# Performance work log

Measured on AMD Instinct MI355X. Metric: run time of the kernel, lower is better.

Reference implementation:

```python
import jax
import jax.numpy as jnp
from jax import lax
import numpy as np

D_MODEL = 1024
BATCH = 4
SEQ = 4096
DEPTH = 1

GLA_HEADS = 4
GLA_DK = D_MODEL // (2 * GLA_HEADS)
GLA_DV = D_MODEL // GLA_HEADS
GLA_LOWRANK = 16
GLA_TAU = 16.0
GLA_CHUNK = 16

ATTN_GROUPS = ((128, 1), (512, 4), (2048, 16))
ATTN_HEADS_PER_GROUP = 4
ATTN_HEAD_DIM = 64
ATTN_HEADS = ATTN_HEADS_PER_GROUP * len(ATTN_GROUPS)
ROPE_THETA = 10000.0

D_FF = 2816
CONV_WIDTH = 3
EPS = 1e-6

GLA_QK_WIDTH = GLA_HEADS * GLA_DK
GLA_V_WIDTH = GLA_HEADS * GLA_DV
ATTN_WIDTH = ATTN_HEADS * ATTN_HEAD_DIM
ATTN_OUT_WIDTH = ATTN_HEADS_PER_GROUP * ATTN_HEAD_DIM
IN_WIDTHS = (GLA_QK_WIDTH, GLA_QK_WIDTH, GLA_V_WIDTH, GLA_V_WIDTH, GLA_LOWRANK,
             ATTN_WIDTH, ATTN_WIDTH, ATTN_WIDTH, D_MODEL, D_MODEL)
D_IN = sum(IN_WIDTHS)


def rmsnorm(x, w):
    xf = x.astype(jnp.float32)
    y = xf * lax.rsqrt(jnp.mean(xf * xf, axis=-1, keepdims=True) + EPS)
    return (y * w.astype(jnp.float32)).astype(x.dtype)


def rotary(t, positions):
    half = t.shape[-1] // 2
    inv_freq = ROPE_THETA ** (-jnp.arange(half, dtype=jnp.float32) / half)
    ang = positions.astype(jnp.float32)[..., None] * inv_freq
    cos = jnp.cos(ang)[:, :, None, :]
    sin = jnp.sin(ang)[:, :, None, :]
    tf = t.astype(jnp.float32)
    t1, t2 = tf[..., :half], tf[..., half:]
    return jnp.concatenate([t1 * cos - t2 * sin, t2 * cos + t1 * sin], axis=-1).astype(t.dtype)


def gla_chunked(q, k, v, log_a):
    B, S, H, dk = q.shape
    dv = v.shape[-1]
    C = GLA_CHUNK
    N = S // C

    def chunks(t):
        return t.astype(jnp.float32).reshape(B, N, C, H, -1).transpose(0, 3, 1, 2, 4)

    qc = chunks(q) * (dk ** -0.5)
    kc, vc, lac = chunks(k), chunks(v), chunks(log_a)
    b = jnp.cumsum(lac, axis=3)
    b_last = b[:, :, :, -1:, :]
    qg = qc * jnp.exp(b)
    kg = kc * jnp.exp(-b)
    kd = kc * jnp.exp(b_last - b)

    causal = jnp.tril(jnp.ones((C, C), dtype=bool))
    attn = jnp.where(causal, jnp.einsum('bhnid,bhnjd->bhnij', qg, kg), 0.0)
    o_intra = jnp.einsum('bhnij,bhnjv->bhniv', attn, vc)

    def step(state, xs):
        qg_n, kd_n, v_n, dec_n = xs
        o_n = jnp.einsum('bhcd,bhdv->bhcv', qg_n, state)
        state = dec_n[..., None] * state + jnp.einsum('bhcd,bhcv->bhdv', kd_n, v_n)
        return state, o_n

    xs = (qg.transpose(2, 0, 1, 3, 4), kd.transpose(2, 0, 1, 3, 4), vc.transpose(2, 0, 1, 3, 4),
          jnp.exp(b_last[:, :, :, 0, :]).transpose(2, 0, 1, 3))
    state0 = jnp.zeros((B, H, dk, dv), jnp.float32)
    _, o_inter = lax.scan(step, state0, xs)
    o = o_intra + o_inter.transpose(1, 2, 0, 3, 4)
    return o.transpose(0, 2, 3, 1, 4).reshape(B, S, H, dv)


def dilated_group_attention(q, k, v, window, dilation):
    B, S, H, Dh = q.shape
    r = dilation
    L = S // r
    blk = window // dilation
    nblk = -(-L // blk)
    Lp = nblk * blk

    def to_sub(t):
        t = t.reshape(B, L, r, H, Dh).transpose(0, 2, 3, 1, 4)
        t = jnp.pad(t, ((0, 0), (0, 0), (0, 0), (0, Lp - L), (0, 0)))
        return t.reshape(B, r, H, nblk, blk, Dh)

    def with_prev(t):
        prev = jnp.pad(t, ((0, 0), (0, 0), (0, 0), (1, 0), (0, 0), (0, 0)))[:, :, :, :-1]
        return jnp.concatenate([prev, t], axis=-2)

    qb = to_sub(q)
    kc = with_prev(to_sub(k))
    vc = with_prev(to_sub(v))
    s = jnp.einsum('brhnid,brhnjd->brhnij', qb, kc).astype(jnp.float32) * (Dh ** -0.5)
    i_idx = jnp.arange(blk)[:, None]
    j_idx = jnp.arange(2 * blk)[None, :]
    dist = i_idx + blk - j_idx
    band = (dist >= 0) & (dist <= blk)
    n_idx = jnp.arange(nblk)[:, None, None]
    valid = band[None] & ((n_idx > 0) | (j_idx >= blk)[None])
    s = jnp.where(valid, s, -jnp.inf)
    m = jnp.max(s, axis=-1, keepdims=True)
    p = jnp.exp(s - m)
    denom = jnp.sum(p, axis=-1, keepdims=True)
    o = jnp.einsum('brhnij,brhnjd->brhnid', p, vc.astype(jnp.float32)) / denom
    lse = (m + jnp.log(denom))[..., 0]
    o = o.reshape(B, r, H, Lp, Dh)[:, :, :, :L].transpose(0, 3, 1, 2, 4).reshape(B, S, H, Dh)
    lse = lse.reshape(B, r, H, Lp)[..., :L].transpose(0, 3, 1, 2).reshape(B, S, H)
    return o, lse


def dilated_attention(aq, ak, av, positions):
    B, S, _ = aq.shape
    q = rotary(aq.reshape(B, S, ATTN_HEADS, ATTN_HEAD_DIM), positions)
    k = rotary(ak.reshape(B, S, ATTN_HEADS, ATTN_HEAD_DIM), positions)
    v = av.reshape(B, S, ATTN_HEADS, ATTN_HEAD_DIM)
    outs, lses = [], []
    for g, (window, dilation) in enumerate(ATTN_GROUPS):
        sl = slice(g * ATTN_HEADS_PER_GROUP, (g + 1) * ATTN_HEADS_PER_GROUP)
        o_g, lse_g = dilated_group_attention(q[:, :, sl], k[:, :, sl], v[:, :, sl], window, dilation)
        outs.append(o_g)
        lses.append(lse_g)
    wts = jax.nn.softmax(jnp.stack(lses, axis=0), axis=0)
    o = jnp.sum(wts[..., None] * jnp.stack(outs, axis=0), axis=0)
    return o.reshape(B, S, ATTN_OUT_WIDTH).astype(aq.dtype)


def causal_conv_ffn_hidden(h, w_up, conv_w, conv_b):
    S = h.shape[1]
    u = h @ w_up
    up = jnp.pad(u, ((0, 0), (CONV_WIDTH - 1, 0), (0, 0)))
    u = conv_b + sum(conv_w[i] * up[:, i:i + S] for i in range(CONV_WIDTH))
    value, gate = jnp.split(u, 2, axis=-1)
    return jax.nn.gelu(gate, approximate=False) * value


def setup_inputs(seed: int = 0) -> dict:
    key = jax.random.key(seed)
    ks = jax.random.split(key, 20)
    f32 = jnp.float32

    def nrm(k, shape, scale):
        return jax.random.normal(k, shape, f32) * scale

    def gain(k, shape):
        return 1.0 + 0.02 * jax.random.normal(k, shape, f32)

    L = DEPTH
    x = nrm(ks[0], (BATCH, SEQ, D_MODEL), 1.0)
    c = nrm(ks[1], (BATCH, D_MODEL), 1.0)
    positions = (jax.random.randint(ks[2], (BATCH, 1), 0, 1024, dtype=jnp.int32)
                 + jnp.arange(SEQ, dtype=jnp.int32)[None, :])
    return {
        'x': x,
        'c': c,
        'positions': positions,
        'ada_w': nrm(ks[3], (L, D_MODEL, 6 * D_MODEL), D_MODEL ** -0.5),
        'ada_b': nrm(ks[4], (L, 6 * D_MODEL), 0.02),
        'norm1_w': gain(ks[5], (L, D_MODEL)),
        'w_in': nrm(ks[6], (L, D_MODEL, D_IN), D_MODEL ** -0.5),
        'gla_gate_w2': nrm(ks[7], (L, GLA_LOWRANK, GLA_QK_WIDTH), GLA_LOWRANK ** -0.5),
        'gla_gate_b': nrm(ks[8], (L, GLA_QK_WIDTH), 0.1),
        'gla_norm_w': gain(ks[9], (L, GLA_DV)),
        'w_gla_branch': nrm(ks[10], (L, GLA_V_WIDTH, D_MODEL), GLA_V_WIDTH ** -0.5),
        'w_attn_branch': nrm(ks[11], (L, ATTN_OUT_WIDTH, D_MODEL), ATTN_OUT_WIDTH ** -0.5),
        'w_out': nrm(ks[12], (L, D_MODEL, D_MODEL), D_MODEL ** -0.5),
        'norm2_w': gain(ks[13], (L, D_MODEL)),
        'w_up': nrm(ks[14], (L, D_MODEL, 2 * D_FF), D_MODEL ** -0.5),
        'conv_w': nrm(ks[15], (L, CONV_WIDTH, 2 * D_FF), CONV_WIDTH ** -0.5),
        'conv_b': nrm(ks[16], (L, 2 * D_FF), 0.01),
        'w_down': nrm(ks[17], (L, D_FF, D_MODEL), D_FF ** -0.5),
        'final_norm_w': gain(ks[18], (D_MODEL,)),
    }


def reference(x, c, positions, ada_w, ada_b, norm1_w, w_in, gla_gate_w2, gla_gate_b, gla_norm_w,
              w_gla_branch, w_attn_branch, w_out, norm2_w, w_up, conv_w, conv_b, w_down, final_norm_w):
    B, S, _ = x.shape
    split_at = np.cumsum(IN_WIDTHS)[:-1].tolist()
    for layer in range(DEPTH):
        mod = jax.nn.silu(c) @ ada_w[layer] + ada_b[layer]
        shift1, scale1, gate1, shift2, scale2, gate2 = jnp.split(mod[:, None, :], 6, axis=-1)

        h = rmsnorm(x, norm1_w[layer]) * (1 + scale1) + shift1
        gq, gk, gv, gr, g_lr, aq, ak, av, merge_a, merge_b = jnp.split(h @ w_in[layer], split_at, axis=-1)

        log_a = jax.nn.log_sigmoid((g_lr @ gla_gate_w2[layer] + gla_gate_b[layer]).astype(jnp.float32)) / GLA_TAU
        o_gla = gla_chunked(gq.reshape(B, S, GLA_HEADS, GLA_DK), gk.reshape(B, S, GLA_HEADS, GLA_DK),
                            gv.reshape(B, S, GLA_HEADS, GLA_DV), log_a.reshape(B, S, GLA_HEADS, GLA_DK))
        o_gla = rmsnorm(o_gla.astype(x.dtype), gla_norm_w[layer]).reshape(B, S, GLA_V_WIDTH) * jax.nn.silu(gr)
        y_gla = o_gla @ w_gla_branch[layer]

        y_attn = dilated_attention(aq, ak, av, positions) @ w_attn_branch[layer]

        mixed = jax.nn.sigmoid(merge_a) * y_gla + jax.nn.sigmoid(merge_b) * y_attn
        x = x + gate1 * (mixed @ w_out[layer])

        h2 = rmsnorm(x, norm2_w[layer]) * (1 + scale2) + shift2
        hidden = causal_conv_ffn_hidden(h2, w_up[layer], conv_w[layer], conv_b[layer])
        x = x + gate2 * (hidden @ w_down[layer])
    return rmsnorm(x, final_norm_w)
```

## Files before the change

kernel.hip:

```cpp
#include <hip/hip_runtime.h>
#include <hip/hip_cooperative_groups.h>
#include <cstdio>
#include <cstdint>
namespace cg = cooperative_groups;


#define LAS __attribute__((address_space(3)))
typedef unsigned short bf16_t;
typedef short bf16x8 __attribute__((ext_vector_type(8)));
typedef float f32x4 __attribute__((ext_vector_type(4)));
typedef float f32x2 __attribute__((ext_vector_type(2)));
typedef unsigned u32x4 __attribute__((ext_vector_type(4)));
typedef unsigned u32x2 __attribute__((ext_vector_type(2)));

constexpr int NB = 4, SEQ = 4096, DM = 1024, NT = NB * SEQ;
constexpr int DIN = 7440, NMAIN = 5376, NGATE = 2048;
constexpr int C_GQ = 0, C_GK = 512, C_GV = 1024, C_GR = 2048, C_AQ = 3072, C_AK = 3840, C_AV = 4608;
constexpr int DFF = 2816, NUP = 5632;
constexpr float EPS = 1e-6f;

constexpr size_t KiB = 1024, MiB = 1024 * 1024;
constexpr size_t WS_MOD = 256 * KiB;
constexpr size_t WS_WLR = 512 * KiB;
constexpr size_t WS_SSQ = 768 * KiB;
// ... 190 lines not shown
#define XB_XGEN(j)  (2304 + 64 * (j))
#define XB_TOP      3328
#define XB_TOPGEN   3392
#define XCD_BAR_WORDS 3456
#define XB_SPIN_CAP (1u << 18)
__device__ __forceinline__ unsigned xb_ld(unsigned* p)              { return __hip_atomic_load(p, __ATOMIC_RELAXED, __HIP_MEMORY_SCOPE_AGENT); }
__device__ __forceinline__ unsigned xb_add(unsigned* p, unsigned v) { return __hip_atomic_fetch_add(p, v, __ATOMIC_RELAXED, __HIP_MEMORY_SCOPE_AGENT); }
__device__ __forceinline__ unsigned xb_xcc_id() { return (unsigned)__builtin_amdgcn_s_getreg((3 << 11) | 20) & 0xFu; }
#define XB_SPIN(cond, bar) do { unsigned _sp = 0; while (cond) { __builtin_amdgcn_s_sleep(1); \
    if ((++_sp & 255u) == 0u) { if (xb_ld(&(bar)[XB_TMO])) break; if (_sp > XB_SPIN_CAP) { atomicAdd(&(bar)[XB_TMO], 1u); break; } } } } while (0)
struct XcdBarrier { unsigned* bar; unsigned x; volatile LAS unsigned* st; };
__device__ __forceinline__ XcdBarrier xcd_barrier_post(unsigned* bar, volatile LAS unsigned* st) {
    XcdBarrier b; b.bar = bar; b.x = xb_xcc_id(); b.st = st;
    if (threadIdx.x == 0) (void)xb_add(&bar[XB_XCNT(b.x)], 1u);
    return b;
}
__device__ __forceinline__ void xcd_barrier_complete(unsigned* bar, unsigned x, unsigned& nloc, unsigned& nx) {
    const unsigned G = gridDim.x * gridDim.y * gridDim.z;
    unsigned sum, cnt, mine, sp = 0u;
    for (;;) {
        sum = 0u; cnt = 0u; mine = 0u;
#pragma unroll
        for (unsigned j = 0; j < 16; ++j) { const unsigned c = xb_ld(&bar[XB_XCNT(j)]); sum += c; cnt += (c > 0u) ? 1u : 0u; mine = (j == x) ? c : mine; }
        if (sum == G) break;
        __builtin_amdgcn_s_sleep(1);
        if ((++sp & 255u) == 0u) { if (xb_ld(&bar[XB_TMO])) break; if (sp > XB_SPIN_CAP) { atomicAdd(&bar[XB_TMO], 1u); break; } }
    }
    nloc = mine > 0u ? mine : 1u; nx = cnt > 0u ? cnt : 1u;
}
__device__ __forceinline__ void xcd_barrier(const XcdBarrier& b) {
    asm volatile("s_waitcnt vmcnt(0)" ::: "memory");
    __syncthreads();
    if (threadIdx.x == 0) {
        unsigned* bar = b.bar;
        __builtin_amdgcn_s_waitcnt(0);
        unsigned nloc = b.st[0], nx = b.st[1];
        if (nloc == 0u) { xcd_barrier_complete(bar, b.x, nloc, nx); b.st[0] = nloc; b.st[1] = nx; }
        const unsigned old = xb_add(&bar[XB_XSUB(b.x)], 1u);
        const unsigned gen = old / nloc;
        if (old + 1u == (gen + 1u) * nloc) {
            __builtin_amdgcn_fence(__ATOMIC_RELEASE, "agent");
            asm volatile("s_waitcnt vmcnt(0)" ::: "memory");
            const unsigned og = xb_add(&bar[XB_TOP], 1u);
            const unsigned tg = og / nx;
            if (og + 1u == (tg + 1u) * nx) xb_add(&bar[XB_TOPGEN], 1u);
            else XB_SPIN(xb_ld(&bar[XB_TOPGEN]) == tg, bar);
            __builtin_amdgcn_fence(__ATOMIC_ACQUIRE, "agent");
            xb_add(&bar[XB_XGEN(b.x)], 1u);
            asm volatile("s_waitcnt vmcnt(0)" ::: "memory");
        } else {
            XB_SPIN(xb_ld(&bar[XB_XGEN(b.x)]) == gen, bar);
            __builtin_amdgcn_fence(__ATOMIC_ACQUIRE, "agent");
            asm volatile("s_waitcnt vmcnt(0)" ::: "memory");
        }
    }
    __syncthreads();
}

struct Args {
    const float* x; const float* c; const int* positions; const float* ada_w; const float* ada_b; const float* norm1_w; const float* w_in;
    const float* gate_w2; const float* gate_b; const float* gla_norm_w; const float* w_gla; const float* w_attn; const float* w_out; const float* norm2_w;
    const float* w_up; const float* conv_w; const float* conv_b; const float* w_down; const float* final_w;
    float* out; unsigned char* ws;
};

typedef const __attribute__((address_space(4))) Args* KArgs;
__device__ __forceinline__ KArgs kargs() { KArgs p = (KArgs)__builtin_amdgcn_kernarg_segment_ptr(); asm volatile("" : "+s"(p)); return p; }

struct Ctx { int tid, lane, wave, gtid, nthr, gw, ngw; LAS unsigned char* lds; };

__device__ __forceinline__ Ctx make_ctx(unsigned char* lds_raw) {
    Ctx X; int t = threadIdx.x; asm volatile("" : "+v"(t)); X.tid = t; X.lane = X.tid & 63; X.wave = __builtin_amdgcn_readfirstlane(X.tid >> 6);
    X.gtid = blockIdx.x * 512 + X.tid; X.nthr = gridDim.x * 512; X.gw = blockIdx.x * 8 + X.wave; X.ngw = gridDim.x * 8; X.lds = (LAS unsigned char*)lds_raw; return X; }

template <int ID, class F> __device__ __forceinline__ void run_gemm(const Ctx& X, const pg8::Gemm g, const F& f) {
    pg8::StaticOrder S; S.init(g.M, g.N, (int)gridDim.x, (int)blockIdx.x);
    pg8::EpiRow8<F> E{f};
    pg8::gemm_phase<pg8::EpiRow8<F>, true>(X.lds, g, S, E);
}

struct FStoreProj { bf16_t* O; const f32x2* rope;
    __device__ __forceinline__ void operator()(int row, int col, f32x4 v0, f32x4 v1) const {
        if (col >= C_AQ && col < C_AV) { const int g8 = ((col - C_AQ) & 63) >> 3; const f32x4* rp = (const f32x4*)(rope + (size_t)row * 32 + 4 * g8); const f32x4 r0 = rp[0], r1 = rp[1];
            const f32x4 cs = {r0[0], r0[2], r1[0], r1[2]}, sn = {r0[1], r0[3], r1[1], r1[3]}; const float sc = col < C_AK ? 0.125f : 1.0f;
            const f32x4 a0 = (v0 * cs - v1 * sn) * sc, a1 = (v1 * cs + v0 * sn) * sc; v0 = a0; v1 = a1; }
        u32x4 w; w.x = pk2(v0[0], v0[1]); w.y = pk2(v0[2], v0[3]); w.z = pk2(v1[0], v1[1]); w.w = pk2(v1[2], v1[3]);
        *(u32x4*)(O + (size_t)row * NMAIN + col) = w; } };
struct FSigmoidSplit { bf16_t* GA; bf16_t* GB;
    __device__ __forceinline__ void operator()(int row, int col, f32x4 v0, f32x4 v1) const {
        u32x4 w; w.x = pk2(sigmoidf_(v0[0]), sigmoidf_(v0[1])); w.y = pk2(sigmoidf_(v0[2]), sigmoidf_(v0[3])); w.z = pk2(sigmoidf_(v1[0]), sigmoidf_(v1[1])); w.w = pk2(sigmoidf_(v1[2]), sigmoidf_(v1[3]));
        if (col < 1024) *(u32x4*)(GA + (size_t)row * DM + col) = w; else *(u32x4*)(GB + (size_t)row * NMAIN + (col - 1024)) = w; } };
__device__ __forceinline__ f32x2 gelu_pk(f32x2 v) {
    const f32x2 av = __builtin_elementwise_abs(v), d = av * 0.2316418882f + 1.0f;
    f32x2 t; t.x = __builtin_amdgcn_rcpf(d.x); t.y = __builtin_amdgcn_rcpf(d.y);
    f32x2 q = t * 0.5307027145f + (-0.7265760135f); q = q * t + 0.7107068705f; q = q * t + (-0.142248368f); q = q * t + 0.127414796f; q = q * t;
    const f32x2 s = (v * v) * (-0.72134752044f);
    f32x2 e; e.x = __builtin_amdgcn_exp2f(s.x); e.y = __builtin_amdgcn_exp2f(s.y);
    const f32x2 m = av * (q * e);
    f32x2 o; o.x = fmaxf(v.x, 0.f) - m.x; o.y = fmaxf(v.y, 0.f) - m.y; return o;
}
__device__ __forceinline__ f32x4 dpp_shr1(f32x4 x) {
    f32x4 r;
#pragma unroll
    for (int j = 0; j < 4; ++j) r[j] = __int_as_float(__builtin_amdgcn_update_dpp(0, __float_as_int(x[j]), 0x111, 0xf, 0xf, false));
    return r;
}
struct EpiConvGeglu {
    static constexpr bool PERM = true, AFTER_DRAIN = false, MIDHOOK = false;
    bf16_t* hidden; const float* conv_w; const float* conv_b;
    template <bool EDGE> __device__ __forceinline__ void body(const f32x4 (&acc)[2][2][4][2], const pg8::Unit& u, int wr, int wc, int fr, int fq) const {
        const int tw0 = 252 * u.pm - 2 + 126 * wr;
        const int chb = 128 * u.pn + 32 * wc + 8 * fq;
#pragma unroll
        for (int n = 0; n < 2; ++n) {
            const int ch = chb + 4 * n;
            const f32x4 wv0 = *(const f32x4*)(conv_w + ch), wv1 = *(const f32x4*)(conv_w + NUP + ch), wv2 = *(const f32x4*)(conv_w + 2 * NUP + ch), bv = *(const f32x4*)(conv_b + ch);
            const f32x4 wg0 = *(const f32x4*)(conv_w + DFF + ch), wg1 = *(const f32x4*)(conv_w + NUP + DFF + ch), wg2 = *(const f32x4*)(conv_w + 2 * NUP + DFF + ch), bg = *(const f32x4*)(conv_b + DFF + ch);
            const f32x4 v7 = dpp_shr1(acc[1][0][3][n]), v6 = dpp_shr1(acc[1][0][2][n]), g7 = dpp_shr1(acc[1][1][3][n]), g6 = dpp_shr1(acc[1][1][2][n]);
#pragma unroll
            for (int k = 0; k < 8; ++k) {
                const int ai = k >> 2, m = k & 3, lr = 8 * fr + k, tau = tw0 + lr, sp = tau & 4095;
                const f32x4 cv = acc[ai][0][m][n], cg = acc[ai][1][m][n];
                const f32x4 p1v = k >= 1 ? acc[(k >= 1 ? k - 1 : 0) >> 2][0][(k >= 1 ? k - 1 : 0) & 3][n] : v7;
                const f32x4 p1g = k >= 1 ? acc[(k >= 1 ? k - 1 : 0) >> 2][1][(k >= 1 ? k - 1 : 0) & 3][n] : g7;
                const f32x4 p2v = k >= 2 ? acc[(k >= 2 ? k - 2 : 0) >> 2][0][(k >= 2 ? k - 2 : 0) & 3][n] : (k == 1 ? v7 : v6);
                const f32x4 p2g = k >= 2 ? acc[(k >= 2 ? k - 2 : 0) >> 2][1][(k >= 2 ? k - 2 : 0) & 3][n] : (k == 1 ? g7 : g6);
                f32x4 val, gat;
                if (EDGE) { const float m1 = sp >= 1 ? 1.f : 0.f, m2 = sp >= 2 ? 1.f : 0.f;
                    val = bv + wv2 * cv + (wv1 * m1) * p1v + (wv0 * m2) * p2v; gat = bg + wg2 * cg + (wg1 * m1) * p1g + (wg0 * m2) * p2g; }
                else { val = bv + wv2 * cv + wv1 * p1v + wv0 * p2v; gat = bg + wg2 * cg + wg1 * p1g + wg0 * p2g; }
                const f32x2 g01 = gelu_pk((f32x2){gat[0], gat[1]}), g23 = gelu_pk((f32x2){gat[2], gat[3]});
                u32x2 w; w.x = pk2(g01.x * val[0], g01.y * val[1]); w.y = pk2(g23.x * val[2], g23.y * val[3]);
                if (lr >= 2 && tau < NT) *(u32x2*)((char*)hidden + (unsigned)(tau * DFF + ch) * 2u) = w;
            }
            asm volatile("" ::: "memory");
        }
    }
    __device__ __forceinline__ void operator()(const f32x4 (&acc)[2][2][4][2], const pg8::Unit& u, int wr, int wc, int fr, int fq) const {
        const int tw0 = 252 * u.pm - 2 + 126 * wr;
        const bool edge = (tw0 <= 1) || ((tw0 & 4095) < 2) || (((tw0 + 127) >> 12) != (tw0 >> 12));
        if (edge) body<true>(acc, u, wr, wc, fr, fq); else body<false>(acc, u, wr, wc, fr, fq);
    }
};

struct EpiMixed2 {
    static constexpr bool PERM = true, AFTER_DRAIN = false, MIDHOOK = true;
    const bf16_t* gA; const bf16_t* gB; bf16_t* O;
    __device__ __forceinline__ void mid(f32x4 (&acc)[2][2][4][2], const pg8::Unit& u, int wr, int wc, int fr, int fq) const {
        const int row0 = u.pm * 256 + wr * 64 + fr, col0 = u.pn * 256 + wc * 32 + 8 * fq;
#pragma unroll
        for (int ai = 0; ai < 2; ++ai)
#pragma unroll
            for (int m = 0; m < 4; ++m) { const int row = row0 + ai * 128 + m * 16;
#pragma unroll
                for (int bj = 0; bj < 2; ++bj) { const int col = col0 + bj * 128;
                    const u32x4 aw = *(const u32x4*)((const char*)gA + (unsigned)(row * DM + col) * 2u), bw = *(const u32x4*)((const char*)gB + (unsigned)(row * NMAIN + col) * 2u);
                    f32x4 r0, r1;
                    r0[0] = lo16(bw.x) * __builtin_amdgcn_rcpf(fmaxf(lo16(aw.x), 1e-20f)); r0[1] = hi16(bw.x) * __builtin_amdgcn_rcpf(fmaxf(hi16(aw.x), 1e-20f));
                    r0[2] = lo16(bw.y) * __builtin_amdgcn_rcpf(fmaxf(lo16(aw.y), 1e-20f)); r0[3] = hi16(bw.y) * __builtin_amdgcn_rcpf(fmaxf(hi16(aw.y), 1e-20f));
                    r1[0] = lo16(bw.z) * __builtin_amdgcn_rcpf(fmaxf(lo16(aw.z), 1e-20f)); r1[1] = hi16(bw.z) * __builtin_amdgcn_rcpf(fmaxf(hi16(aw.z), 1e-20f));
                    r1[2] = lo16(bw.w) * __builtin_amdgcn_rcpf(fmaxf(lo16(aw.w), 1e-20f)); r1[3] = hi16(bw.w) * __builtin_amdgcn_rcpf(fmaxf(hi16(aw.w), 1e-20f));
                    acc[ai][bj][m][0] *= r0; acc[ai][bj][m][1] *= r1;
                    asm volatile("" ::: "memory"); } }
    }
    __device__ __forceinline__ void operator()(const f32x4 (&acc)[2][2][4][2], const pg8::Unit& u, int wr, int wc, int fr, int fq) const {
        const int row0 = u.pm * 256 + wr * 64 + fr, col0 = u.pn * 256 + wc * 32 + 8 * fq;
#pragma unroll
// ... 174 lines not shown
      for (int idx = X.gtid; idx < NT * 32; idx += X.nthr) { const int t = idx >> 5, i = idx & 31;
          const double rev = (double)a->positions[t] * INVF_REV[i]; const float fr = (float)(rev - floor(rev));
          rope[idx] = (f32x2){__builtin_amdgcn_cosf(fr), __builtin_amdgcn_sinf(fr)}; } }
}

template <int MODE> __device__ __forceinline__ void norm_pass(const Ctx& X, KArgs a, const float* xin, bf16_t* hout, float* fout) {
    unsigned char* ws = a->ws;
    const float* modp = (const float*)(ws + WS_MODP); float* mod = (float*)(ws + WS_MOD);
    if (MODE == 0) { for (int idx = X.gtid; idx < 4 * 6144; idx += X.nthr) { const int b = idx / 6144, j = idx % 6144; float s = a->ada_b[j];
            float pv[32];
#pragma unroll
            for (int kc = 0; kc < 32; ++kc) pv[kc] = modp[(size_t)(kc * 4 + b) * 6144 + j];
#pragma unroll
            for (int kc = 0; kc < 32; ++kc) s += pv[kc];
            mod[idx] = s; } }
    LAS float* gs = (LAS float*)X.lds;
    LAS bf16_t* hs = (LAS bf16_t*)(X.lds + 8192);
    for (int rt = blockIdx.x; rt < NT / 64; rt += gridDim.x) {
        const int row0 = rt * 64, b = row0 >> 12;
        __syncthreads();
        for (int idx = X.tid; idx < DM; idx += 512) {
            float g, s;
            if (MODE == 0) { float sc = a->ada_b[1024 + idx], sh = a->ada_b[idx];
                float pa[32], pb[32];
#pragma unroll
                for (int kc = 0; kc < 32; ++kc) { pa[kc] = modp[(size_t)(kc * 4 + b) * 6144 + 1024 + idx]; pb[kc] = modp[(size_t)(kc * 4 + b) * 6144 + idx]; }
#pragma unroll
                for (int kc = 0; kc < 32; ++kc) { sc += pa[kc]; sh += pb[kc]; }
                g = a->norm1_w[idx] * (1.0f + sc); s = sh; }
            else if (MODE == 1) { g = a->norm2_w[idx] * (1.0f + mod[b * 6144 + 4096 + idx]); s = mod[b * 6144 + 3072 + idx]; }
            else { g = a->final_w[idx]; s = 0.f; }
            gs[idx] = g; gs[1024 + idx] = s;
        }
        __syncthreads();
#pragma unroll 1
        for (int rb = 0; rb < 8; rb += 4) {
            f32x4 v[4][4];
#pragma unroll
            for (int r = 0; r < 4; ++r) { const f32x4* xr = (const f32x4*)(xin + (size_t)(row0 + X.wave * 8 + rb + r) * DM) + X.lane;
#pragma unroll
                for (int j = 0; j < 4; ++j) v[r][j] = __builtin_nontemporal_load(xr + 64 * j); }
#pragma unroll
            for (int r = 0; r < 4; ++r) {
                const int lr = X.wave * 8 + rb + r, row = row0 + lr;
                float ss = 0.f;
#pragma unroll
                for (int j = 0; j < 4; ++j) ss += (v[r][j][0] * v[r][j][0] + v[r][j][1] * v[r][j][1]) + (v[r][j][2] * v[r][j][2] + v[r][j][3] * v[r][j][3]);
                const float rstd = 1.0f / sqrtf(wave_sum(ss) * (1.0f / DM) + EPS);
#pragma unroll
                for (int j = 0; j < 4; ++j) { const int k = 4 * X.lane + 256 * j;
                    const f32x4 g = *(const LAS f32x4*)(gs + k), sft = *(const LAS f32x4*)(gs + 1024 + k);
                    const f32x4 y = v[r][j] * rstd * g + sft;
                    if (MODE == 2) { *((f32x4*)(fout + (size_t)row * DM) + X.lane + 64 * j) = y; }
                    else { u32x2 w; w.x = pk2(y[0], y[1]); w.y = pk2(y[2], y[3]);
                        *(u32x2*)(hout + (size_t)row * DM + k) = w;
                        if (MODE == 0) *(LAS u32x2*)(hs + lr * 1032 + k) = w; } }
            }
        }
        if (MODE == 0) {
            __syncthreads();
            const bf16_t* wlr = (const bf16_t*)(ws + WS_WLR);
            const int mt = X.wave & 3, kh = X.wave >> 2, fr = X.lane & 15, fq = X.lane >> 4;
            f32x4 acc = {0.f, 0.f, 0.f, 0.f};
#pragma unroll 4
            for (int ks = 0; ks < 16; ++ks) { const int k0 = kh * 512 + ks * 32 + 8 * fq;
                const bf16x8 av = *(const LAS bf16x8*)(hs + (16 * mt + fr) * 1032 + k0);
                const bf16x8 bv = *(const bf16x8*)(wlr + fr * 1024 + k0);
                acc = __builtin_amdgcn_mfma_f32_16x16x32_bf16(av, bv, acc, 0, 0, 0); }
            LAS f32x4* red = (LAS f32x4*)X.lds;
            if (kh == 1) red[mt * 64 + X.lane] = acc;
            __syncthreads();
            if (kh == 0) { const f32x4 o = acc + red[mt * 64 + X.lane]; float* glr = (float*)(ws + WS_GLR);
#pragma unroll
                for (int e = 0; e < 4; ++e) glr[(size_t)(row0 + 16 * mt + 4 * fq + e) * 16 + fr] = o[e]; }
        }
    }
}

constexpr int QP = 72, VP = 264;
__device__ __forceinline__ void attn_mfma(const Ctx& X, KArgs a, int dry = 0) {
    bf16_t* proj = (bf16_t*)(a->ws + WS_BIG); const f32x2* rope = (const f32x2*)(a->ws + WS_ROPE); float* lse = (float*)(a->ws + WS_LSE);
    LAS bf16_t* Qs = (LAS bf16_t*)X.lds; LAS bf16_t* Ks = (LAS bf16_t*)(X.lds + 128 * QP * 2); LAS bf16_t* Vt = (LAS bf16_t*)(X.lds + 384 * QP * 2);
    const int fr = X.lane & 15, fq = X.lane >> 4, w = X.wave, i0 = 16 * w;
    for (int unit = blockIdx.x; unit < 1536; unit += gridDim.x) {
        const int b = unit / 384, rem = unit % 384, h = rem >> 5, pn = rem & 31, g = h >> 2, hg = h & 3;
        const int r = (g == 0) ? 1 : (g == 1 ? 4 : 16), nblk = 32 / r, p = pn / nblk, n = pn % nblk;
        const int tb = b * SEQ + p;
        __syncthreads();
        { const int i = X.tid >> 2, c = X.tid & 3; const int t = tb + (128 * n + i) * r; const bf16_t* src = proj + (size_t)t * NMAIN + C_AQ + h * 64 + 16 * c;
          *(LAS u32x4*)(Qs + i * QP + 16 * c) = *(const u32x4*)src; *(LAS u32x4*)(Qs + i * QP + 16 * c + 8) = *(const u32x4*)(src + 8); }
#pragma unroll
        for (int q = 0; q < 2; ++q) { const int idx = X.tid + 512 * q, j = idx >> 2, c = idx & 3; int m = 128 * (n - 1) + j; m = m < 0 ? 0 : m; const int t = tb + m * r;
            const bf16_t* src = proj + (size_t)t * NMAIN + C_AK + h * 64 + 16 * c;
            *(LAS u32x4*)(Ks + j * QP + 16 * c) = *(const u32x4*)src; *(LAS u32x4*)(Ks + j * QP + 16 * c + 8) = *(const u32x4*)(src + 8); }
#pragma unroll
        for (int q = 0; q < 4; ++q) { const int idx = X.tid + 512 * q, j = idx & 255, c = idx >> 8; int m = 128 * (n - 1) + j; m = m < 0 ? 0 : m; const int t = tb + m * r;
            const u32x4 wv = *(const u32x4*)(proj + (size_t)t * NMAIN + C_AV + h * 64 + 8 * c);
            LAS bf16_t* vp = Vt + (8 * c) * VP + j;
            vp[0 * VP] = (bf16_t)(wv.x & 0xffff); vp[1 * VP] = (bf16_t)(wv.x >> 16); vp[2 * VP] = (bf16_t)(wv.y & 0xffff); vp[3 * VP] = (bf16_t)(wv.y >> 16);
            vp[4 * VP] = (bf16_t)(wv.z & 0xffff); vp[5 * VP] = (bf16_t)(wv.z >> 16); vp[6 * VP] = (bf16_t)(wv.w & 0xffff); vp[7 * VP] = (bf16_t)(wv.w >> 16); }
        __syncthreads();
        bf16x8 bq[2];
#pragma unroll
        for (int ks = 0; ks < 2; ++ks) bq[ks] = *(const LAS bf16x8*)(Qs + (i0 + fr) * QP + 32 * ks + 8 * fq);
        f32x4 sc[9];
#pragma unroll
        for (int q = 0; q < 9; ++q) { sc[q] = (f32x4){0.f, 0.f, 0.f, 0.f};
#pragma unroll
            for (int ks = 0; ks < 2; ++ks) { const bf16x8 ak = *(const LAS bf16x8*)(Ks + (16 * (w + q) + fr) * QP + 32 * ks + 8 * fq); sc[q] = __builtin_amdgcn_mfma_f32_16x16x32_bf16(ak, bq[ks], sc[q], 0, 0, 0); } }
        const int iq = i0 + fr;
        float mx = -INFINITY;
#pragma unroll
        for (int q = 0; q < 9; ++q)
#pragma unroll
            for (int e = 0; e < 4; ++e) { const int j = 16 * (w + q) + 4 * fq + e, dist = iq + 128 - j; const bool valid = (dist >= 0) && (dist <= 128) && (n > 0 || j >= 128);
                sc[q][e] = valid ? sc[q][e] : -INFINITY; mx = fmaxf(mx, sc[q][e]); }
        mx = fmaxf(mx, __shfl_xor(mx, 16)); mx = fmaxf(mx, __shfl_xor(mx, 32));
        float l = 0.f;
#pragma unroll
        for (int q = 0; q < 9; ++q)
#pragma unroll
            for (int e = 0; e < 4; ++e) { sc[q][e] = __expf(sc[q][e] - mx); l += sc[q][e]; }
        l += __shfl_xor(l, 16); l += __shfl_xor(l, 32);
        f32x4 o[4];
#pragma unroll
        for (int dt = 0; dt < 4; ++dt) o[dt] = (f32x4){0.f, 0.f, 0.f, 0.f};
#pragma unroll
        for (int c = 0; c < 5; ++c) { const int jtA = w + 2 * c; int jtB = w + 2 * c + 1; jtB = jtB > 15 ? 15 : jtB;
            const f32x4 pa = sc[2 * c]; const f32x4 pb = (2 * c + 1 <= 8) ? sc[(2 * c + 1 <= 8) ? 2 * c + 1 : 8] : (f32x4){0.f, 0.f, 0.f, 0.f};
            u32x4 pw; pw.x = pk2(pa[0], pa[1]); pw.y = pk2(pa[2], pa[3]); pw.z = pk2(pb[0], pb[1]); pw.w = pk2(pb[2], pb[3]);
            const bf16x8 bfrag = __builtin_bit_cast(bf16x8, pw);
#pragma unroll
            for (int dt = 0; dt < 4; ++dt) { const LAS bf16_t* vr = Vt + (16 * dt + fr) * VP + 4 * fq;
                const u32x2 lo = *(const LAS u32x2*)(vr + 16 * jtA), hi = *(const LAS u32x2*)(vr + 16 * jtB); const u32x4 av = {lo.x, lo.y, hi.x, hi.y};
                o[dt] = __builtin_amdgcn_mfma_f32_16x16x32_bf16(__builtin_bit_cast(bf16x8, av), bfrag, o[dt], 0, 0, 0); } }
        const float il = 1.0f / l; const int tq = tb + (128 * n + iq) * r;
        bf16_t* op = (dry ? proj + (size_t)NT * NMAIN + (size_t)(tq & 63) * NMAIN : proj + (size_t)tq * NMAIN) + C_AQ + h * 64 + 4 * fq;
#pragma unroll
        for (int dt = 0; dt < 4; ++dt) { u32x2 wv; wv.x = pk2(o[dt][0] * il, o[dt][1] * il); wv.y = pk2(o[dt][2] * il, o[dt][3] * il); *(u32x2*)(op + 16 * dt) = wv; }
        if (fq == 0) lse[((size_t)g * NT + tq) * 4 + hg] = mx + __logf(l);
    }
}

__device__ __forceinline__ void attn_combine(const Ctx& X, KArgs a) {
    bf16_t* proj = (bf16_t*)(a->ws + WS_BIG); const float* lse = (const float*)(a->ws + WS_LSE);
    for (int base = X.gtid; base < NT * 32; base += 4 * X.nthr) {
        u32x4 o0[4], o1[4], o2[4]; float l0[4], l1[4], l2[4];
#pragma unroll
        for (int q = 0; q < 4; ++q) { const int idx = base + q * X.nthr; if (idx < NT * 32) { const int t = idx >> 5, c8 = (idx & 31) * 8, hg = c8 >> 6;
            l0[q] = lse[((size_t)0 * NT + t) * 4 + hg]; l1[q] = lse[((size_t)1 * NT + t) * 4 + hg]; l2[q] = lse[((size_t)2 * NT + t) * 4 + hg];
            const bf16_t* p = proj + (size_t)t * NMAIN + C_AQ + c8; o0[q] = *(const u32x4*)p; o1[q] = *(const u32x4*)(p + 256); o2[q] = *(const u32x4*)(p + 512); } }
#pragma unroll
        for (int q = 0; q < 4; ++q) { const int idx = base + q * X.nthr; if (idx < NT * 32) { const int t = idx >> 5, c8 = (idx & 31) * 8;
            const float mx = fmaxf(l0[q], fmaxf(l1[q], l2[q])); float w0 = __expf(l0[q] - mx), w1 = __expf(l1[q] - mx), w2 = __expf(l2[q] - mx); const float inv = 1.0f / (w0 + w1 + w2); w0 *= inv; w1 *= inv; w2 *= inv;
            float f0[8], f1[8], f2[8], o[8]; unpack8(o0[q], f0); unpack8(o1[q], f1); unpack8(o2[q], f2);
#pragma unroll
            for (int e = 0; e < 8; ++e) o[e] = w0 * f0[e] + w1 * f1[e] + w2 * f2[e];
            *(u32x4*)(proj + (size_t)t * NMAIN + C_AQ + c8) = pack8(o); } }
    }
}

constexpr int GP = 136;
__device__ __forceinline__ void gla_bcum(KArgs a, int tid, int t0, int h, LAS float* segtot, LAS float* glrs, float (&bc)[32], float& tot) {
    const int d = tid & 127, seg = __builtin_amdgcn_readfirstlane(tid >> 7), col = h * 128 + d;
    const float* glr = (const float*)(a->ws + WS_GLR);
    float w2r[16];
#pragma unroll
    for (int j = 0; j < 16; ++j) w2r[j] = a->gate_w2[j * 512 + col];
    const float bias = a->gate_b[col];
    *(LAS f32x4*)(glrs + tid * 4) = *(const f32x4*)(glr + (size_t)t0 * 16 + tid * 4);
    __syncthreads();
    float run = 0.f;
#pragma unroll
    for (int r = 0; r < 32; ++r) { const LAS f32x4* gp = (const LAS f32x4*)(glrs + (seg * 32 + r) * 16);
        float z = bias;
#pragma unroll
        for (int q = 0; q < 4; ++q) { const f32x4 g = gp[q]; z += g[0] * w2r[4 * q] + g[1] * w2r[4 * q + 1] + g[2] * w2r[4 * q + 2] + g[3] * w2r[4 * q + 3]; }
        const float la = (fminf(z, 0.f) - __logf(1.0f + __expf(-fabsf(z)))) * (1.0f / 16.0f);
        run += la; bc[r] = run; }
    segtot[seg * 128 + d] = run;
    __syncthreads();
    float off = 0.f; tot = 0.f;
#pragma unroll
    for (int s2 = 0; s2 < 4; ++s2) { const float v = segtot[s2 * 128 + d]; tot += v; if (s2 < seg) off += v; }
#pragma unroll
    for (int r = 0; r < 32; ++r) bc[r] += off;
}
__device__ __forceinline__ void gla_stage_vT(const bf16_t* proj, int tid, int t0, int h, LAS bf16_t* vT) {
#pragma unroll
    for (int q = 0; q < 8; ++q) { const int i = tid >> 2, c = (tid & 3) + 4 * q;
        const u32x4 wv = *(const u32x4*)(proj + (size_t)(t0 + i) * NMAIN + C_GV + h * 256 + 8 * c);
        LAS bf16_t* vp = vT + (8 * c) * GP + i;
        vp[0 * GP] = (bf16_t)(wv.x & 0xffff); vp[1 * GP] = (bf16_t)(wv.x >> 16); vp[2 * GP] = (bf16_t)(wv.y & 0xffff); vp[3 * GP] = (bf16_t)(wv.y >> 16);
        vp[4 * GP] = (bf16_t)(wv.z & 0xffff); vp[5 * GP] = (bf16_t)(wv.z >> 16); vp[6 * GP] = (bf16_t)(wv.w & 0xffff); vp[7 * GP] = (bf16_t)(wv.w >> 16); }
}
__device__ __forceinline__ void gla_a1(const Ctx& X, KArgs a, float* kvt, float* decb) {
    const bf16_t* proj = (const bf16_t*)(a->ws + WS_BIG);
    LAS bf16_t* kdT = (LAS bf16_t*)X.lds; LAS bf16_t* vT = (LAS bf16_t*)(X.lds + 128 * GP * 2); LAS float* segtot = (LAS float*)(X.lds + 384 * GP * 2);
    const int fr = X.lane & 15, fq = X.lane >> 4, w = X.wave;
    for (int unit = blockIdx.x; unit < 512; unit += gridDim.x) {
        const int bh = unit >> 5, n = unit & 31, b = bh >> 2, h = bh & 3, t0 = b * SEQ + n * 128;
        __syncthreads();
        float bc[32], tot; gla_bcum(a, X.tid, t0, h, segtot, (LAS float*)vT, bc, tot);
        { const int d = X.tid & 127, seg = X.tid >> 7;
#pragma unroll
          for (int r8 = 0; r8 < 4; ++r8) { float kd[8];
#pragma unroll
              for (int e = 0; e < 8; ++e) { const int r = r8 * 8 + e; kd[e] = bf2f(proj[(size_t)(t0 + seg * 32 + r) * NMAIN + C_GK + h * 128 + d]) * __expf(tot - bc[r]); }
              *(LAS u32x4*)(kdT + d * GP + seg * 32 + r8 * 8) = pack8(kd); }
          if (seg == 0) decb[unit * 128 + d] = __expf(tot); }
        gla_stage_vT(proj, X.tid, t0, h, vT);
        __syncthreads();
        f32x4 acc[8][2];
#pragma unroll
        for (int mt = 0; mt < 8; ++mt) { acc[mt][0] = (f32x4){0.f, 0.f, 0.f, 0.f}; acc[mt][1] = (f32x4){0.f, 0.f, 0.f, 0.f}; }
#pragma unroll
        for (int ks = 0; ks < 4; ++ks) {
            bf16x8 bfr[2];
#pragma unroll
            for (int nt = 0; nt < 2; ++nt) bfr[nt] = *(const LAS bf16x8*)(vT + (32 * w + 16 * nt + fr) * GP + 32 * ks + 8 * fq);
#pragma unroll
            for (int mt = 0; mt < 8; ++mt) { const bf16x8 af = *(const LAS bf16x8*)(kdT + (16 * mt + fr) * GP + 32 * ks + 8 * fq);
#pragma unroll
                for (int nt = 0; nt < 2; ++nt) acc[mt][nt] = __builtin_amdgcn_mfma_f32_16x16x32_bf16(af, bfr[nt], acc[mt][nt], 0, 0, 0); }
        }
// ... 186 lines not shown
```

Baseline: 829.4 us.

## Reuse previous K/V block across consecutive attention units and simplify masking

Attention work units are now assigned to each block as a contiguous range rather than a grid stride. Consecutive units on the same head can then keep the previous 128-key K/V block in a double-buffered LDS half and load only the new block. The causal mask is reduced to per-tile checks. The log2(e) factor is folded into the Q scale so softmax can use exp2 directly, with the LSE corrected afterwards. Contiguous assignment may unbalance load across blocks, and halving loads only pays off when units share a window.

```diff
diff --git a/kernel.hip b/kernel.hip
--- a/kernel.hip
+++ b/kernel.hip
@@ -296,7 +296,7 @@
 struct FStoreProj { bf16_t* O; const f32x2* rope;
     __device__ __forceinline__ void operator()(int row, int col, f32x4 v0, f32x4 v1) const {
         if (col >= C_AQ && col < C_AV) { const int g8 = ((col - C_AQ) & 63) >> 3; const f32x4* rp = (const f32x4*)(rope + (size_t)row * 32 + 4 * g8); const f32x4 r0 = rp[0], r1 = rp[1];
-            const f32x4 cs = {r0[0], r0[2], r1[0], r1[2]}, sn = {r0[1], r0[3], r1[1], r1[3]}; const float sc = col < C_AK ? 0.125f : 1.0f;
+            const f32x4 cs = {r0[0], r0[2], r1[0], r1[2]}, sn = {r0[1], r0[3], r1[1], r1[3]}; const float sc = col < C_AK ? 0.125f * 1.44269504088896f : 1.0f;
             const f32x4 a0 = (v0 * cs - v1 * sn) * sc, a1 = (v1 * cs + v0 * sn) * sc; v0 = a0; v1 = a1; }
         u32x4 w; w.x = pk2(v0[0], v0[1]); w.y = pk2(v0[2], v0[3]); w.z = pk2(v1[0], v1[1]); w.w = pk2(v1[2], v1[3]);
         *(u32x4*)(O + (size_t)row * NMAIN + col) = w; } };
@@ -637,24 +637,32 @@
     bf16_t* proj = (bf16_t*)(a->ws + WS_BIG); const f32x2* rope = (const f32x2*)(a->ws + WS_ROPE); float* lse = (float*)(a->ws + WS_LSE);
     LAS bf16_t* Qs = (LAS bf16_t*)X.lds; LAS bf16_t* Ks = (LAS bf16_t*)(X.lds + 128 * QP * 2); LAS bf16_t* Vt = (LAS bf16_t*)(X.lds + 384 * QP * 2);
     const int fr = X.lane & 15, fq = X.lane >> 4, w = X.wave, i0 = 16 * w;
-    for (int unit = blockIdx.x; unit < 1536; unit += gridDim.x) {
+    const int per = (1536 + (int)gridDim.x - 1) / (int)gridDim.x, u0 = (int)blockIdx.x * per, u1 = (u0 + per < 1536) ? u0 + per : 1536;
+    int cur_half = 1;
+    for (int unit = u0; unit < u1; ++unit) {
         const int b = unit / 384, rem = unit % 384, h = rem >> 5, pn = rem & 31, g = h >> 2, hg = h & 3;
         const int r = (g == 0) ? 1 : (g == 1 ? 4 : 16), nblk = 32 / r, p = pn / nblk, n = pn % nblk;
         const int tb = b * SEQ + p;
+        const bool reuse = (unit > u0) && (n >= 1);
+        if (reuse) cur_half ^= 1;
+        const int prev_half = cur_half ^ 1;
         __syncthreads();
         { const int i = X.tid >> 2, c = X.tid & 3; const int t = tb + (128 * n + i) * r; const bf16_t* src = proj + (size_t)t * NMAIN + C_AQ + h * 64 + 16 * c;
           *(LAS u32x4*)(Qs + i * QP + 16 * c) = *(const u32x4*)src; *(LAS u32x4*)(Qs + i * QP + 16 * c + 8) = *(const u32x4*)(src + 8); }
-#pragma unroll
-        for (int q = 0; q < 2; ++q) { const int idx = X.tid + 512 * q, j = idx >> 2, c = idx & 3; int m = 128 * (n - 1) + j; m = m < 0 ? 0 : m; const int t = tb + m * r;
-            const bf16_t* src = proj + (size_t)t * NMAIN + C_AK + h * 64 + 16 * c;
-            *(LAS u32x4*)(Ks + j * QP + 16 * c) = *(const u32x4*)src; *(LAS u32x4*)(Ks + j * QP + 16 * c + 8) = *(const u32x4*)(src + 8); }
-#pragma unroll
-        for (int q = 0; q < 4; ++q) { const int idx = X.tid + 512 * q, j = idx & 255, c = idx >> 8; int m = 128 * (n - 1) + j; m = m < 0 ? 0 : m; const int t = tb + m * r;
-            const u32x4 wv = *(const u32x4*)(proj + (size_t)t * NMAIN + C_AV + h * 64 + 8 * c);
-            LAS bf16_t* vp = Vt + (8 * c) * VP + j;
-            vp[0 * VP] = (bf16_t)(wv.x & 0xffff); vp[1 * VP] = (bf16_t)(wv.x >> 16); vp[2 * VP] = (bf16_t)(wv.y & 0xffff); vp[3 * VP] = (bf16_t)(wv.y >> 16);
-            vp[4 * VP] = (bf16_t)(wv.z & 0xffff); vp[5 * VP] = (bf16_t)(wv.z >> 16); vp[6 * VP] = (bf16_t)(wv.w & 0xffff); vp[7 * VP] = (bf16_t)(wv.w >> 16); }
+        for (int blk = reuse ? 1 : 0; blk < 2; ++blk) {
+            const int half = blk ? cur_half : prev_half;
+            { const int j = X.tid >> 2, c = X.tid & 3; int m = 128 * (n - 1 + blk) + j; m = m < 0 ? 0 : m; const int t = tb + m * r;
+              const bf16_t* src = proj + (size_t)t * NMAIN + C_AK + h * 64 + 16 * c;
+              *(LAS u32x4*)(Ks + (half * 128 + j) * QP + 16 * c) = *(const u32x4*)src; *(LAS u32x4*)(Ks + (half * 128 + j) * QP + 16 * c + 8) = *(const u32x4*)(src + 8); }
+#pragma unroll
+            for (int q = 0; q < 2; ++q) { const int idx = X.tid + 512 * q, j = idx & 127, c = idx >> 7; int m = 128 * (n - 1 + blk) + j; m = m < 0 ? 0 : m; const int t = tb + m * r;
+                const u32x4 wv = *(const u32x4*)(proj + (size_t)t * NMAIN + C_AV + h * 64 + 8 * c);
+                LAS bf16_t* vp = Vt + (8 * c) * VP + half * 128 + j;
+                vp[0 * VP] = (bf16_t)(wv.x & 0xffff); vp[1 * VP] = (bf16_t)(wv.x >> 16); vp[2 * VP] = (bf16_t)(wv.y & 0xffff); vp[3 * VP] = (bf16_t)(wv.y >> 16);
+                vp[4 * VP] = (bf16_t)(wv.z & 0xffff); vp[5 * VP] = (bf16_t)(wv.z >> 16); vp[6 * VP] = (bf16_t)(wv.w & 0xffff); vp[7 * VP] = (bf16_t)(wv.w >> 16); }
+        }
         __syncthreads();
+#define KOFF(t_) ((((t_) >> 3) ? cur_half : prev_half) * 128 + 16 * ((t_) & 7))
         bf16x8 bq[2];
 #pragma unroll
         for (int ks = 0; ks < 2; ++ks) bq[ks] = *(const LAS bf16x8*)(Qs + (i0 + fr) * QP + 32 * ks + 8 * fq);
@@ -662,20 +670,22 @@
 #pragma unroll
         for (int q = 0; q < 9; ++q) { sc[q] = (f32x4){0.f, 0.f, 0.f, 0.f};
 #pragma unroll
-            for (int ks = 0; ks < 2; ++ks) { const bf16x8 ak = *(const LAS bf16x8*)(Ks + (16 * (w + q) + fr) * QP + 32 * ks + 8 * fq); sc[q] = __builtin_amdgcn_mfma_f32_16x16x32_bf16(ak, bq[ks], sc[q], 0, 0, 0); } }
+            for (int ks = 0; ks < 2; ++ks) { const bf16x8 ak = *(const LAS bf16x8*)(Ks + (KOFF(w + q) + fr) * QP + 32 * ks + 8 * fq); sc[q] = __builtin_amdgcn_mfma_f32_16x16x32_bf16(ak, bq[ks], sc[q], 0, 0, 0); } }
         const int iq = i0 + fr;
         float mx = -INFINITY;
 #pragma unroll
-        for (int q = 0; q < 9; ++q)
-#pragma unroll
-            for (int e = 0; e < 4; ++e) { const int j = 16 * (w + q) + 4 * fq + e, dist = iq + 128 - j; const bool valid = (dist >= 0) && (dist <= 128) && (n > 0 || j >= 128);
-                sc[q][e] = valid ? sc[q][e] : -INFINITY; mx = fmaxf(mx, sc[q][e]); }
+        for (int q = 0; q < 9; ++q) { const bool tile_ok = (n > 0) || (w + q >= 8);
+#pragma unroll
+            for (int e = 0; e < 4; ++e) { bool valid = tile_ok;
+                if (q == 0) valid = valid && (4 * fq + e >= fr);
+                if (q == 8) valid = valid && (4 * fq + e <= fr);
+                sc[q][e] = valid ? sc[q][e] : -INFINITY; mx = fmaxf(mx, sc[q][e]); } }
         mx = fmaxf(mx, __shfl_xor(mx, 16)); mx = fmaxf(mx, __shfl_xor(mx, 32));
         float l = 0.f;
 #pragma unroll
         for (int q = 0; q < 9; ++q)
 #pragma unroll
-            for (int e = 0; e < 4; ++e) { sc[q][e] = __expf(sc[q][e] - mx); l += sc[q][e]; }
+            for (int e = 0; e < 4; ++e) { sc[q][e] = __builtin_amdgcn_exp2f(sc[q][e] - mx); l += sc[q][e]; }
         l += __shfl_xor(l, 16); l += __shfl_xor(l, 32);
         f32x4 o[4];
 #pragma unroll
@@ -687,15 +697,16 @@
             const bf16x8 bfrag = __builtin_bit_cast(bf16x8, pw);
 #pragma unroll
             for (int dt = 0; dt < 4; ++dt) { const LAS bf16_t* vr = Vt + (16 * dt + fr) * VP + 4 * fq;
-                const u32x2 lo = *(const LAS u32x2*)(vr + 16 * jtA), hi = *(const LAS u32x2*)(vr + 16 * jtB); const u32x4 av = {lo.x, lo.y, hi.x, hi.y};
+                const u32x2 lo = *(const LAS u32x2*)(vr + KOFF(jtA)), hi = *(const LAS u32x2*)(vr + KOFF(jtB)); const u32x4 av = {lo.x, lo.y, hi.x, hi.y};
                 o[dt] = __builtin_amdgcn_mfma_f32_16x16x32_bf16(__builtin_bit_cast(bf16x8, av), bfrag, o[dt], 0, 0, 0); } }
         const float il = 1.0f / l; const int tq = tb + (128 * n + iq) * r;
         bf16_t* op = (dry ? proj + (size_t)NT * NMAIN + (size_t)(tq & 63) * NMAIN : proj + (size_t)tq * NMAIN) + C_AQ + h * 64 + 4 * fq;
 #pragma unroll
         for (int dt = 0; dt < 4; ++dt) { u32x2 wv; wv.x = pk2(o[dt][0] * il, o[dt][1] * il); wv.y = pk2(o[dt][2] * il, o[dt][3] * il); *(u32x2*)(op + 16 * dt) = wv; }
-        if (fq == 0) lse[((size_t)g * NT + tq) * 4 + hg] = mx + __logf(l);
-    }
-}
+        if (fq == 0) lse[((size_t)g * NT + tq) * 4 + hg] = mx * 0.6931471805599453f + __logf(l);
+    }
+}
+#undef KOFF
 
 __device__ __forceinline__ void attn_combine(const Ctx& X, KArgs a) {
     bf16_t* proj = (bf16_t*)(a->ws + WS_BIG); const float* lse = (const float*)(a->ws + WS_LSE);
```

Result: no change. 825.1 us (-0.5%).
